# Optimization experiments

Measured on AMD Instinct MI355X. Metric: run time of the kernel, lower is better.

The kernel has to match this reference:

```python
"""Hybrid bidirectional encoder layer (Hymba-style parallel head groups) for two request batches.

Each layer: RMSNorm -> one combined input projection whose columns are split between
(A) a bidirectional order-2 Hyena gated long convolution (512 channels) and
(B) a bidirectional mLSTM matrix memory (4 heads x 128), outputs concatenated -> one output
projection -> residual; then RMSNorm -> gated MLP with centred depthwise conv (width 3) -> residual.
A final RMSNorm follows the trunk.

Inputs : x_prompt (BATCH, SEQ, D_MODEL), x_sample (DEC_BATCH, DEC_SEQ, D_MODEL), weights.
Outputs: (y_prompt (BATCH, SEQ, D_MODEL), y_sample (DEC_BATCH, DEC_SEQ, D_MODEL)).
"""
import math
import jax, jax.numpy as jnp
from jax import lax

D_MODEL = 1024
BATCH = 4
SEQ = 8192
DEPTH = 1
DEC_BATCH = 16
DEC_SEQ = 4096

MIX_WIDTH = D_MODEL
HY_WIDTH = MIX_WIDTH // 2
ML_WIDTH = MIX_WIDTH - HY_WIDTH
ML_HEADS = 4
ML_HEAD_DIM = ML_WIDTH // ML_HEADS
ML_CHUNK = 64
HY_ORDER = 2
HY_EMB = 33
HY_BANDS = (HY_EMB - 1) // 2
HY_FILTER_HIDDEN = 64
HY_DECAY_TARGET = 1e-2
HY_FAST_DECAY_PCT = 0.3
HY_SLOW_DECAY_PCT = 1.5
HY_MAX_DECAY = math.log(HY_DECAY_TARGET) / HY_FAST_DECAY_PCT
HY_MIN_DECAY = math.log(HY_DECAY_TARGET) / HY_SLOW_DECAY_PCT
D_FF = 2816
EPS = 1e-6

OFF_Q = 3 * HY_WIDTH
OFF_K = OFF_Q + ML_WIDTH
OFF_V = OFF_K + ML_WIDTH
OFF_O = OFF_V + ML_WIDTH
OFF_G = OFF_O + ML_WIDTH
N_GATE = 4 * ML_HEADS
P_IN = OFF_G + N_GATE
CONV_CH = OFF_V


F32 = jnp.float32


def rmsnorm(x, g):
    xf = x.astype(F32)
    y = xf * lax.rsqrt(jnp.mean(jnp.square(xf), axis=-1, keepdims=True) + EPS)
    return (y * g.astype(F32)).astype(x.dtype)


def dwconv3(x, w, b):
    xp = jnp.pad(x, ((0, 0), (1, 1), (0, 0)))
    return xp[:, :-2] * w[0] + xp[:, 1:-1] * w[1] + xp[:, 2:] * w[2] + b


def hyena_filter_spectrum(L, w1, b1, fr1, w2, b2, fr2, w3):
    t = jnp.linspace(0.0, 1.0, L, dtype=F32)[:, None]
    freqs = jnp.linspace(1e-4, HY_BANDS - 1, HY_BANDS, dtype=F32)
    ang = (2.0 * math.pi / L) * jnp.arange(L, dtype=F32)[:, None] * freqs[None, :]
    z = jnp.concatenate([t, jnp.cos(ang), -jnp.sin(ang)], axis=-1)
    h = jnp.sin(fr1.astype(F32) * (z @ w1.astype(F32) + b1.astype(F32)))
    h = jnp.sin(fr2.astype(F32) * (h @ w2.astype(F32) + b2.astype(F32)))
    h = (h @ w3.astype(F32)).reshape(L, 2, HY_ORDER, HY_WIDTH)
    deltas = jnp.abs(jnp.linspace(HY_MIN_DECAY, HY_MAX_DECAY, HY_WIDTH, dtype=F32))
    h = h * jnp.exp(-t * deltas)[:, None, None, :]
    kern = jnp.concatenate([h[:, 0], jnp.zeros((1, HY_ORDER, HY_WIDTH), F32), h[:0:-1, 1]], axis=0)
    kern = kern * lax.rsqrt(jnp.sum(jnp.square(kern), axis=0, keepdims=True))
    return jnp.fft.rfft(kern, axis=0)


def hyena_mix(x1, x2, v, kspec, bias):
    L = v.shape[1]
    bias = bias.astype(F32)

    def long_conv(z, ks, d):
        zf = jnp.fft.rfft(z, n=2 * L, axis=1)
        return jnp.fft.irfft(zf * ks[None], n=2 * L, axis=1)[:, :L] + d * z

    z = x1.astype(F32) * long_conv(v.astype(F32), kspec[:, 0], bias[0])
    return x2.astype(F32) * long_conv(z, kspec[:, 1], bias[1])


def mlstm_chunkwise(q, k, v, ig, fg):
    B, H, S, DH = q.shape
    NC = S // ML_CHUNK
    q = q.reshape(B, H, NC, ML_CHUNK, DH)
    k = k.reshape(B, H, NC, ML_CHUNK, DH)
    v = v.reshape(B, H, NC, ML_CHUNK, DH)
    ig = ig.reshape(B, H, NC, ML_CHUNK)
    b = jnp.cumsum(jax.nn.log_sigmoid(fg).reshape(B, H, NC, ML_CHUNK), axis=-1)
    b_last = b[..., -1]
    a = b_last[..., None] - b + ig
    m_loc = jnp.max(a, axis=-1)
    w_loc = jnp.exp(a - m_loc[..., None])
    kw = k * w_loc[..., None]
    C_loc = jnp.einsum('bhcsk,bhcsv->bhckv', kw, v)
    n_loc = jnp.sum(kw, axis=3)

    def step(carry, xs):
        C, n, m = carry
        C_l, n_l, m_l, bl = xs
        m_new = jnp.maximum(bl + m, m_l)
        s_old = jnp.exp(bl + m - m_new)
        s_loc = jnp.exp(m_l - m_new)
        C_new = s_old[..., None, None] * C + s_loc[..., None, None] * C_l
        n_new = s_old[..., None] * n + s_loc[..., None] * n_l
        return (C_new, n_new, m_new), (C, n, m)

    init = (jnp.zeros((B, H, DH, DH), F32), jnp.zeros((B, H, DH), F32), jnp.zeros((B, H), F32))
    xs = (jnp.moveaxis(C_loc, 2, 0), jnp.moveaxis(n_loc, 2, 0),
          jnp.moveaxis(m_loc, 2, 0), jnp.moveaxis(b_last, 2, 0))
    _, (C_prev, n_prev, m_prev) = lax.scan(step, init, xs)
    m_prev = jnp.transpose(m_prev, (1, 2, 0))

    g = b + m_prev[..., None]
    D = b[..., :, None] - b[..., None, :] + ig[..., None, :]
    mask = jnp.tril(jnp.ones((ML_CHUNK, ML_CHUNK), dtype=bool))
    D = jnp.where(mask, D, -jnp.inf)
    m_t = jnp.maximum(g, jnp.max(D, axis=-1))
    Sm = jnp.einsum('bhctd,bhcsd->bhcts', q, k) * jnp.exp(D - m_t[..., None])
    inter = jnp.exp(g - m_t)
    num = inter[..., None] * jnp.einsum('bhctk,cbhkv->bhctv', q, C_prev) \
        + jnp.einsum('bhcts,bhcsv->bhctv', Sm, v)
    den = inter * jnp.einsum('bhctk,cbhk->bhct', q, n_prev) + jnp.sum(Sm, axis=-1)
    h = num / jnp.maximum(jnp.abs(den), jnp.exp(-m_t))[..., None]
    return h.reshape(B, H, S, DH)


def mlstm_bidir(q, k, v, gates):
    B, S = q.shape[0], q.shape[1]
    g = gates.reshape(B, S, 4, ML_HEADS).transpose(2, 0, 3, 1)
    q, k, v = (a.transpose(0, 2, 1, 3) for a in (q, k, v))
    flip = lambda a: jnp.flip(a, axis=2)
    h_f = mlstm_chunkwise(q, k, v, g[0], g[1])
    h_b = flip(mlstm_chunkwise(flip(q), flip(k), flip(v), flip(g[2]), flip(g[3])))
    return (h_f + h_b).transpose(0, 2, 1, 3)


def encoder_layer(x, norm1_g, w_in, conv_w, conv_b, gate_b, filt_w1, filt_b1, filt_freq1,
                  filt_w2, filt_b2, filt_freq2, filt_w3, hy_bias, ml_norm_g, w_out,
                  norm2_g, w_up, ffn_conv_w, ffn_conv_b, w_down):
    B, S, _ = x.shape
    h = rmsnorm(x, norm1_g)
    proj = h @ w_in
    cp = dwconv3(proj[..., :CONV_CH], conv_w, conv_b)
    x1 = cp[..., :HY_WIDTH]
    x2 = cp[..., HY_WIDTH:2 * HY_WIDTH]
    hv = cp[..., 2 * HY_WIDTH:OFF_Q]
    kspec = hyena_filter_spectrum(S, filt_w1, filt_b1, filt_freq1, filt_w2, filt_b2, filt_freq2, filt_w3)
    y_hy = hyena_mix(x1, x2, hv, kspec, hy_bias).astype(x.dtype)
    q = jax.nn.silu(cp[..., OFF_Q:OFF_K].astype(F32)).reshape(B, S, ML_HEADS, ML_HEAD_DIM)
    k = (jax.nn.silu(cp[..., OFF_K:OFF_V].astype(F32)) * (ML_HEAD_DIM ** -0.5)).reshape(B, S, ML_HEADS, ML_HEAD_DIM)
    v = proj[..., OFF_V:OFF_O].astype(F32).reshape(B, S, ML_HEADS, ML_HEAD_DIM)
    o = jax.nn.sigmoid(proj[..., OFF_O:OFF_G].astype(F32))
    gates = proj[..., OFF_G:].astype(F32) + gate_b.astype(F32)
    hm = mlstm_bidir(q, k, v, gates)
    hm = hm * lax.rsqrt(jnp.mean(jnp.square(hm), axis=-1, keepdims=True) + EPS)
    hm = hm.reshape(B, S, ML_WIDTH) * ml_norm_g.astype(F32)
    y_ml = (o * hm).astype(x.dtype)
    x = x + jnp.concatenate([y_hy, y_ml], axis=-1) @ w_out
    h = rmsnorm(x, norm2_g)
    u = dwconv3(h @ w_up, ffn_conv_w, ffn_conv_b)
    val, gate = u[..., :D_FF], u[..., D_FF:]
    return x + (jax.nn.silu(gate) * val) @ w_down


def trunk(x, layer_params, final_g):
    for l in range(DEPTH):
        x = encoder_layer(x, *[p[l] for p in layer_params])
    return rmsnorm(x, final_g)


def setup_inputs(seed: int = 0) -> dict:
    key = jax.random.key(seed)
    ks = jax.random.split(key, 28)
    nrm = lambda k, shape, scale: jax.random.normal(k, shape, F32) * scale
    is_f = jnp.array([0.0, 1.0, 0.0, 1.0], F32)[None, :, None]
    gate_b = jnp.where(is_f > 0,
                       3.0 + 3.0 * jax.random.uniform(ks[5], (DEPTH, 4, ML_HEADS), F32),
                       0.1 * jax.random.normal(ks[6], (DEPTH, 4, ML_HEADS), F32)).reshape(DEPTH, N_GATE)
    return {
        "x_prompt": nrm(ks[0], (BATCH, SEQ, D_MODEL), 1.0),
        "x_sample": nrm(ks[1], (DEC_BATCH, DEC_SEQ, D_MODEL), 1.0),
        "norm1_g": 1.0 + nrm(ks[2], (DEPTH, D_MODEL), 0.02),
        "w_in": nrm(ks[3], (DEPTH, D_MODEL, P_IN), D_MODEL ** -0.5),
        "conv_w": nrm(ks[4], (DEPTH, 3, CONV_CH), 3 ** -0.5),
        "conv_b": nrm(ks[7], (DEPTH, CONV_CH), 0.02),
        "gate_b": gate_b,
        "filt_w1": nrm(ks[8], (DEPTH, HY_EMB, HY_FILTER_HIDDEN), HY_EMB ** -0.5),
        "filt_b1": nrm(ks[9], (DEPTH, HY_FILTER_HIDDEN), 0.1),
        "filt_freq1": 1.0 + nrm(ks[10], (DEPTH, HY_FILTER_HIDDEN), 0.1),
        "filt_w2": nrm(ks[11], (DEPTH, HY_FILTER_HIDDEN, HY_FILTER_HIDDEN), HY_FILTER_HIDDEN ** -0.5),
        "filt_b2": nrm(ks[12], (DEPTH, HY_FILTER_HIDDEN), 0.1),
        "filt_freq2": 1.0 + nrm(ks[13], (DEPTH, HY_FILTER_HIDDEN), 0.1),
        "filt_w3": nrm(ks[14], (DEPTH, HY_FILTER_HIDDEN, 2 * HY_ORDER * HY_WIDTH), HY_FILTER_HIDDEN ** -0.5),
        "hy_bias": nrm(ks[15], (DEPTH, HY_ORDER, HY_WIDTH), 0.1),
        "ml_norm_g": 1.0 + nrm(ks[16], (DEPTH, ML_WIDTH), 0.02),
        "w_out": nrm(ks[17], (DEPTH, MIX_WIDTH, D_MODEL), MIX_WIDTH ** -0.5),
        "norm2_g": 1.0 + nrm(ks[18], (DEPTH, D_MODEL), 0.02),
        "w_up": nrm(ks[19], (DEPTH, D_MODEL, 2 * D_FF), D_MODEL ** -0.5),
        "ffn_conv_w": nrm(ks[20], (DEPTH, 3, 2 * D_FF), 3 ** -0.5),
        "ffn_conv_b": nrm(ks[21], (DEPTH, 2 * D_FF), 0.02),
        "w_down": nrm(ks[22], (DEPTH, D_FF, D_MODEL), D_FF ** -0.5),
        "final_g": 1.0 + nrm(ks[23], (D_MODEL,), 0.02),
    }


def reference(x_prompt, x_sample, norm1_g, w_in, conv_w, conv_b, gate_b, filt_w1, filt_b1,
              filt_freq1, filt_w2, filt_b2, filt_freq2, filt_w3, hy_bias, ml_norm_g, w_out,
              norm2_g, w_up, ffn_conv_w, ffn_conv_b, w_down, final_g):
    layer_params = (norm1_g, w_in, conv_w, conv_b, gate_b, filt_w1, filt_b1, filt_freq1,
                    filt_w2, filt_b2, filt_freq2, filt_w3, hy_bias, ml_norm_g, w_out,
                    norm2_g, w_up, ffn_conv_w, ffn_conv_b, w_down)
    y_prompt = trunk(x_prompt, layer_params, final_g)
    y_sample = trunk(x_sample, layer_params, final_g)
    return (y_prompt, y_sample)
```

## Files before the change

kernel.hip:

```cpp
#include <hip/hip_runtime.h>
#include <hip/hip_cooperative_groups.h>
#include <cstdio>
#include <cstdint>
namespace cg = cooperative_groups;

#define LAS __attribute__((address_space(3)))
typedef unsigned short bf16_t;
typedef short bf16x8 __attribute__((ext_vector_type(8)));
typedef short bf16x4 __attribute__((ext_vector_type(4)));
typedef float f32x4 __attribute__((ext_vector_type(4)));
typedef float f32x2 __attribute__((ext_vector_type(2)));
typedef unsigned u32x4 __attribute__((ext_vector_type(4)));
typedef unsigned u32x2 __attribute__((ext_vector_type(2)));

constexpr int MTOK = 98304, MPR = 32768, DM = 1024, NP1 = 3584, PIN = 3600, FF = 2816, FF2 = 5632;
constexpr size_t MiB = 1u << 20;
constexpr size_t HXN = (size_t)MTOK * 512;
constexpr size_t WS_CTL = 0;
constexpr size_t WS_W1T = 1 * MiB;
constexpr size_t WS_W2T = 8 * MiB;
constexpr size_t WS_W3T = 10 * MiB;
constexpr size_t WS_W4T = 21 * MiB;
constexpr size_t WS_HID = 27 * MiB;
constexpr size_t WS_GATES = 30 * MiB;
constexpr size_t WS_R1 = 36 * MiB;
constexpr size_t R1_PAD_ROWS = 256;
constexpr size_t WS_HX = 232 * MiB;
constexpr size_t WS_QKVO = 520 * MiB;
constexpr size_t WS_ACT = WS_HX;
constexpr size_t WS_YH = 904 * MiB;
constexpr size_t WS_H2U = 761 * MiB;
constexpr size_t WS_BAR = 512 * 1024;
constexpr size_t WS_SS2 = 560 * 1024;
constexpr size_t WS_SS = 4096;
constexpr size_t WS_END = 1000 * MiB;
static_assert(WS_H2U >= WS_ACT + (size_t)MTOK * FF * 2 + 2048 && WS_H2U + (size_t)(MTOK + 1024) * 2048 <= WS_END, "ws map");
static_assert(WS_R1 + (R1_PAD_ROWS + MTOK + 1024) * 2048 <= WS_HX, "ws map");
static_assert(WS_ACT + (size_t)MTOK * FF * 2 <= WS_YH, "ws map");
constexpr size_t OUT_SPEC0 = 0;
constexpr size_t OUT_SPEC1 = 128 * MiB;
constexpr size_t OUT_HF = 192 * MiB;
constexpr size_t OUT_HB = 288 * MiB;
constexpr size_t OUT_TAPS = OUT_HF;

constexpr int LDS_BYTES = 150528;

__device__ __forceinline__ unsigned pk2(float lo, float hi) { unsigned r; asm("v_cvt_pk_bf16_f32 %0, %1, %2" : "=v"(r) : "v"(lo), "v"(hi)); return r; }
__device__ __forceinline__ unsigned f2bf(float f) { return pk2(f, f) & 0xffffu; }
__device__ __forceinline__ float bflo(unsigned w) { return __builtin_bit_cast(float, w << 16); }
__device__ __forceinline__ float bfhi(unsigned w) { return __builtin_bit_cast(float, w & 0xffff0000u); }
__device__ __forceinline__ float bf1(bf16_t b) { return __builtin_bit_cast(float, ((unsigned)b) << 16); }
__device__ __forceinline__ int opaque_tid() { int t = (int)__builtin_amdgcn_workitem_id_x(); asm volatile("" : "+v"(t)); return t; }
__device__ __forceinline__ float xshfl(float v, int src) { return __builtin_bit_cast(float, __builtin_amdgcn_ds_bpermute(src << 2, __builtin_bit_cast(int, v))); }
__device__ __forceinline__ float xshfl_xor(float v, int m) { return xshfl(v, (opaque_tid() & 63) ^ m); }
__device__ __forceinline__ float wave_sum(float v) {
#pragma unroll
// ... 216 lines not shown
            }
#pragma unroll
            for (int m = 0; m < 4; ++m) {
                const int row = row0 + ai * 128 + m * 16;
                float* o = out + (size_t)row * DM + col0;
                bf16_t* hb = H2U + (size_t)row * DM + col0;
                float s = 0.f;
#pragma unroll
                for (int bj = 0; bj < 2; ++bj) {
                    const f32x4 v0 = xr4[m][bj][0] + acc[ai][bj][m][0], v1 = xr4[m][bj][1] + acc[ai][bj][m][1];
                    *(f32x4*)(o + bj * 128) = v0; *(f32x4*)(o + bj * 128 + 4) = v1;
                    s += (v0.x * v0.x + v0.y * v0.y) + (v0.z * v0.z + v0.w * v0.w) + (v1.x * v1.x + v1.y * v1.y) + (v1.z * v1.z + v1.w * v1.w);
                    const f32x4 h0 = v0 * gv[bj][0], h1 = v1 * gv[bj][1];
                    u32x4 w; w.x = cvt_pk_bf16(h0[0], h0[1]); w.y = cvt_pk_bf16(h0[2], h0[3]); w.z = cvt_pk_bf16(h1[0], h1[1]); w.w = cvt_pk_bf16(h1[2], h1[3]);
                    *(u32x4*)(hb + bj * 128) = w;
                }
                s += xshfl_xor(s, 16); s += xshfl_xor(s, 32);
                if (fq == 0) atomicAdd(SS + row, s);
            }
        }
    }
};
struct EpiG4 {
    static constexpr bool PERM = true;
    const float* xmid; bf16_t* OB; float* SS2;
    __device__ __forceinline__ void operator()(f32x4 (&acc)[2][2][4][2], const Unit& u, int wr_, int wc_, int fr_, int fq_) const {
        const int tid_e = opaque_tid(), wid_e = __builtin_amdgcn_readfirstlane(tid_e >> 6), wr = wid_e >> 2, wc = wid_e & 3, fr = tid_e & 15, fq = (tid_e & 63) >> 4; (void)wr_; (void)wc_; (void)fr_; (void)fq_;
        const int row0 = u.pm * 256 + wr * 64 + fr, col0 = u.pn * 256 + wc * 32 + 8 * fq;
#pragma unroll
        for (int ai = 0; ai < 2; ++ai) {
            f32x4 xr4[4][2][2];
#pragma unroll
            for (int m = 0; m < 4; ++m) {
                const float* o = xmid + (size_t)(row0 + ai * 128 + m * 16) * DM + col0;
#pragma unroll
                for (int bj = 0; bj < 2; ++bj) { xr4[m][bj][0] = *(const f32x4*)(o + bj * 128); xr4[m][bj][1] = *(const f32x4*)(o + bj * 128 + 4); }
            }
#pragma unroll
            for (int m = 0; m < 4; ++m) {
                const int row = row0 + ai * 128 + m * 16;
                bf16_t* ob = OB + (size_t)row * DM + col0;
                float s = 0.f;
#pragma unroll
                for (int bj = 0; bj < 2; ++bj) {
                    const f32x4 v0 = xr4[m][bj][0] + acc[ai][bj][m][0], v1 = xr4[m][bj][1] + acc[ai][bj][m][1];
                    s += (v0.x * v0.x + v0.y * v0.y) + (v0.z * v0.z + v0.w * v0.w) + (v1.x * v1.x + v1.y * v1.y) + (v1.z * v1.z + v1.w * v1.w);
                    u32x4 w; w.x = cvt_pk_bf16(v0[0], v0[1]); w.y = cvt_pk_bf16(v0[2], v0[3]); w.z = cvt_pk_bf16(v1[0], v1[1]); w.w = cvt_pk_bf16(v1[2], v1[3]);
                    *(u32x4*)(ob + bj * 128) = w;
                }
                s += xshfl_xor(s, 16); s += xshfl_xor(s, 32);
                if (fq == 0) atomicAdd(SS2 + row, s);
            }
        }
    }
};
__device__ __forceinline__ float dpp_row_shr1(float x) { return __builtin_bit_cast(float, __builtin_amdgcn_update_dpp(0, __builtin_bit_cast(int, x), 0x111, 0xf, 0xf, false)); }
__device__ __forceinline__ float dpp_row_shl1(float x) { return __builtin_bit_cast(float, __builtin_amdgcn_update_dpp(0, __builtin_bit_cast(int, x), 0x101, 0xf, 0xf, false)); }
__device__ __forceinline__ bool seq_start(int g) { return g < MPR ? ((g & 8191) == 0) : ((g & 4095) == 0); }
struct EpiG3 {
    static constexpr bool PERM = true;
    const float* cw; const float* cb; bf16_t* ACT; const float* SS;
    __device__ __forceinline__ void operator()(f32x4 (&acc)[2][2][4][2], const Unit& u, int wr_, int wc_, int fr_, int fq_) const {
        const int tid_e = opaque_tid(), wid_e = __builtin_amdgcn_readfirstlane(tid_e >> 6), wr = wid_e >> 2, wc = wid_e & 3, fr = tid_e & 15, fq = (tid_e & 63) >> 4; (void)wr_; (void)wc_; (void)fr_; (void)fq_;
        const int gbase = u.pm * 252 + wr * 126 + 8 * fr - 1;
        const int ch0 = u.pn * 128 + wc * 32 + 8 * fq;
        {
            const float* sp = SS + gbase;
            float rs[8];
#pragma unroll
            for (int i = 0; i < 8; ++i) rs[i] = sp[i];
#pragma unroll
            for (int i = 0; i < 8; ++i) {
                const float r = rsqrtf(rs[i] * (1.f / DM) + 1e-6f);
#pragma unroll
// ... 28 lines not shown
                    const float ng = (i == 7) ? Gn : acc[(i + 1 > 7 ? 7 : i + 1) >> 2][1][(i + 1 > 7 ? 7 : i + 1) & 3][n][e];
                    const bool sti = seq_start(gbase + i), eni = seq_start(gbase + i + 1);
                    const float cv = wv1 * cvv + bv + (sti ? 0.f : wv0 * pv) + (eni ? 0.f : wv2 * nv);
                    const float cgt = wg1 * cgg + bg + (sti ? 0.f : wg0 * pg) + (eni ? 0.f : wg2 * ng);
                    acc[i >> 2][0][i & 3][n][e] = cv * cgt * fsigmoid(cgt);
                    pv = cvv; pg = cgg;
                }
                dep = acc[1][0][3][n][e];
            }
#pragma unroll
        for (int i = 0; i < 8; ++i) {
            const int li = 8 * fr + i, g = gbase + i;
            if (li >= 1 && li <= 126 && g < MTOK) {
                const f32x4 v0 = acc[i >> 2][0][i & 3][0], v1 = acc[i >> 2][0][i & 3][1];
                u32x4 w; w.x = cvt_pk_bf16(v0[0], v0[1]); w.y = cvt_pk_bf16(v0[2], v0[3]); w.z = cvt_pk_bf16(v1[0], v1[1]); w.w = cvt_pk_bf16(v1[2], v1[3]);
                *(u32x4*)(ACT + (size_t)g * FF + ch0) = w;
            }
        }
    }
};
}

__device__ __forceinline__ int padidx(int p) { return p + ((p >> 6) << 2); }
__device__ __forceinline__ float cos16(int k) { switch (k & 7) { case 0: return 1.f; case 1: return 0.92387953251f; case 2: return 0.70710678119f; case 3: return 0.38268343237f; case 4: return 0.f; case 5: return -0.38268343237f; case 6: return -0.70710678119f; default: return -0.92387953251f; } }
__device__ __forceinline__ float sin16(int k) { switch (k & 7) { case 0: return 0.f; case 1: return 0.38268343237f; case 2: return 0.70710678119f; case 3: return 0.92387953251f; case 4: return 1.f; case 5: return 0.92387953251f; case 6: return 0.70710678119f; default: return 0.38268343237f; } }
template <int R> __device__ __forceinline__ constexpr int bitrev_r(int i) { int r = 0; for (int b = 1, c = R >> 1; b < R; b <<= 1, c >>= 1) if (i & b) r |= c; return r; }
typedef f32x2 cplx;
__device__ __forceinline__ cplx cmul(cplx a, cplx w) { const cplx sw = __builtin_shufflevector(a, a, 1, 0); return a * (cplx){w.x, w.x} + sw * (cplx){-w.y, w.y}; }
__device__ __forceinline__ cplx cmulc(cplx a, cplx w) { const cplx sw = __builtin_shufflevector(a, a, 1, 0); return a * (cplx){w.x, w.x} + sw * (cplx){w.y, -w.y}; }
template <int R, bool ZH> __device__ __forceinline__ void reg_fft_fwd(cplx (&x)[R]) {
#pragma unroll
    for (int half = R / 2; half >= 1; half >>= 1) {
#pragma unroll
        for (int i = 0; i < R; ++i) {
            if ((i & half) == 0) {
                const int j = i + half, k16 = (i & (half - 1)) * 8 / half;
                const cplx a = x[i], b = x[j];
                cplx d;
                if (ZH && half == R / 2) { d = a; } else { x[i] = a + b; d = a - b; }
                if (k16 == 0) x[j] = d;
                else if (k16 == 4) { cplx t; t.x = d.y; t.y = -d.x; x[j] = t; }
                else x[j] = cmulc(d, (cplx){cos16(k16), sin16(k16)});
            }
        }
    }
}
// ... 3 lines not shown
#pragma unroll
        for (int i = 0; i < R; ++i) {
            if ((i & half) == 0) {
                const int j = i + half, k16 = (i & (half - 1)) * 8 / half;
                const cplx a = x[i]; cplx b = x[j];
                if (k16 == 0) {}
                else if (k16 == 4) { cplx t; t.x = -b.y; t.y = b.x; b = t; }
                else b = cmul(b, (cplx){cos16(k16), sin16(k16)});
                x[i] = a + b;
                if (!(OH && half == R / 2)) x[j] = a - b;
            }
        }
    }
}
template <int R> __device__ __forceinline__ void tw_powers(cplx w1, cplx (&P)[R]) {
    P[0] = (cplx){1.f, 0.f}; P[1] = w1;
    if (R > 2) { P[2] = cmul(w1, w1); P[3] = cmul(P[2], w1); }
    if (R > 4) { P[4] = cmul(P[2], P[2]); P[5] = cmul(P[4], w1); P[6] = cmul(P[3], P[3]); P[7] = cmul(P[4], P[3]); }
    if (R > 8) { P[8] = cmul(P[4], P[4]); P[9] = cmul(P[8], w1); P[10] = cmul(P[5], P[5]); P[11] = cmul(P[8], P[3]); P[12] = cmul(P[6], P[6]); P[13] = cmul(P[8], P[5]); P[14] = cmul(P[7], P[7]); P[15] = cmul(P[8], P[7]); }
}
template <int R, bool INV, bool NOTW, bool HALF, int MBLK, int NN, int NZ = 1> __device__ __forceinline__ void fft_pass(LAS cplx* Z, const LAS cplx* TW) {
    constexpr int s = MBLK / R;
    constexpr int ZSTR = NN + NN / 16;
#define FOFF(k) ((k) * s + ((((k) * s) >> 6) << 2))
    constexpr int TSH = 16384 / MBLK;
    for (int t = opaque_tid(); t < NN / R; t += 512) {
        const int j = t % s, b0 = (t / s) * MBLK + j;
        LAS cplx* zp = Z + padidx(b0);
        cplx x[NZ][R]; cplx P[R];
        if (!INV) {
#pragma unroll
            for (int z = 0; z < NZ; ++z) {
#pragma unroll
                for (int k = 0; k < (HALF ? R / 2 : R); ++k) x[z][k] = zp[z * ZSTR + FOFF(k)];
                if (HALF) {
#pragma unroll
                    for (int k = R / 2; k < R; ++k) x[z][k] = (cplx){0.f, 0.f};
                }
            }
            if (!NOTW) tw_powers<R>(TW[j * TSH], P);
#pragma unroll
            for (int z = 0; z < NZ; ++z) {
                reg_fft_fwd<R, HALF>(x[z]);
#pragma unroll
                for (int i = 0; i < R; ++i) { const int q = bitrev_r<R>(i); zp[z * ZSTR + FOFF(q)] = (NOTW || q == 0) ? x[z][i] : cmulc(x[z][i], P[q]); }
            }
        } else {
#pragma unroll
            for (int z = 0; z < NZ; ++z)
#pragma unroll
                for (int i = 0; i < R; ++i) { const int q = bitrev_r<R>(i); x[z][i] = zp[z * ZSTR + FOFF(q)]; }
// ... 11 lines not shown
        }
    }
    LBAR();
}
template <int NN> __device__ __forceinline__ void fft_fwd_full(LAS cplx* Z, const LAS cplx* TW) {
    fft_pass<16, false, false, false, NN, NN>(Z, TW); fft_pass<16, false, false, false, NN / 16, NN>(Z, TW); fft_pass<16, false, false, false, NN / 256, NN>(Z, TW);
    fft_pass<NN / 4096, false, true, false, NN / 4096, NN>(Z, TW);
}
template <int NN, int NZ> __device__ __forceinline__ void fft_conv(LAS cplx* Z, const LAS cplx* TW, const cplx* const (&Kp)[NZ]) {
    constexpr int R4 = NN / 4096, NIT = NN / R4 / 512, ZSTR = NN + NN / 16;
    const int tid = opaque_tid();
    f32x4 kk[NZ][NIT][R4 / 2];
#pragma unroll
    for (int z = 0; z < NZ; ++z)
#pragma unroll
        for (int i = 0; i < NIT; ++i)
#pragma unroll
            for (int h = 0; h < R4 / 2; ++h) kk[z][i][h] = *(const f32x4*)(Kp[z] + R4 * (tid + 512 * i) + 2 * h);
    fft_pass<16, false, false, true, NN, NN, NZ>(Z, TW); fft_pass<16, false, false, false, NN / 16, NN, NZ>(Z, TW); fft_pass<16, false, false, false, NN / 256, NN, NZ>(Z, TW);
#pragma unroll
    for (int z = 0; z < NZ; ++z)
#pragma unroll
        for (int i = 0; i < NIT; ++i) {
            LAS cplx* zp = Z + z * ZSTR + padidx(R4 * (tid + 512 * i));
            cplx x[R4], kc[R4];
#pragma unroll
            for (int h = 0; h < R4 / 2; ++h) { const f32x4 v = *(const LAS f32x4*)(zp + 2 * h); x[2 * h] = (cplx){v.x, v.y}; x[2 * h + 1] = (cplx){v.z, v.w}; kc[2 * h] = (cplx){kk[z][i][h].x, kk[z][i][h].y}; kc[2 * h + 1] = (cplx){kk[z][i][h].z, kk[z][i][h].w}; }
            reg_fft_fwd<R4, false>(x);
#pragma unroll
            for (int q = 0; q < R4; ++q) x[q] = cmul(x[q], kc[bitrev_r<R4>(q)]);
            reg_fft_inv<R4, false>(x);
#pragma unroll
            for (int h = 0; h < R4 / 2; ++h) { f32x4 v; v.x = x[2 * h].x; v.y = x[2 * h].y; v.z = x[2 * h + 1].x; v.w = x[2 * h + 1].y; *(LAS f32x4*)(zp + 2 * h) = v; }
        }
    LBAR();
    fft_pass<16, true, false, false, NN / 256, NN, NZ>(Z, TW); fft_pass<16, true, false, false, NN / 16, NN, NZ>(Z, TW); fft_pass<16, true, false, true, NN, NN, NZ>(Z, TW);
}
__device__ __forceinline__ void tw_init(LAS cplx* TW) {
    for (int j = opaque_tid(); j < 1024; j += 512) { const float r = (float)j * (1.0f / 16384.0f); cplx w; w.x = __builtin_amdgcn_cosf(r); w.y = __builtin_amdgcn_sinf(r); TW[j] = w; }
}

constexpr int FFT_LDS = (16384 + 1024) * 8;
constexpr int FFT_AUX = FFT_LDS;
constexpr int FFT_TW = FFT_LDS + 544;

__device__ __forceinline__ void taps_item(LAS unsigned char* lds, int it, const float* HID, const float* w3, unsigned char* outb) {
    const int tid = opaque_tid();
// ... 2 lines not shown
    const int L = lsel ? 4096 : 8192, t = tt * 512 + tid;
    LAS float* W = (LAS float*)lds;
    LBAR();
    for (int i = tid; i < 4096; i += 512) { const int j = i >> 6, c = i & 63; W[c * 64 + j] = w3[(size_t)j * 2048 + ct * 64 + c]; }
    f32x4 h[16];
    const f32x4* hr = (const f32x4*)(HID + ((lsel ? (size_t)8192 : 0) + t) * 64);
#pragma unroll
    for (int q = 0; q < 16; ++q) h[q] = hr[q];
    LBAR();
    float* dst = (float*)(outb + OUT_TAPS) + (lsel ? (size_t)2048 * 8192 : 0) + (size_t)(ct * 64) * L + t;
#pragma unroll 2
    for (int c = 0; c < 64; ++c) {
        float d0 = 0.f, d1 = 0.f;
#pragma unroll
        for (int q = 0; q < 16; ++q) { const f32x4 w = *(const LAS f32x4*)(W + c * 64 + 4 * q); d0 += h[q].x * w.x + h[q].z * w.z; d1 += h[q].y * w.y + h[q].w * w.w; }
        dst[(size_t)c * L] = d0 + d1;
    }
}

__device__ __forceinline__ void spectrum_item(LAS unsigned char* lds, int item, const float* hy_bias, unsigned char* outb) {
    const int tid = opaque_tid();
    const int lsel = item >> 10, order = (item >> 9) & 1, ch = item & 511;
    const int L = lsel ? 4096 : 8192, N = 2 * L;
    LAS f32x2* Z = (LAS f32x2*)lds; LAS cplx* TW = (LAS cplx*)(lds + FFT_TW); tw_init(TW);
    LAS float* aux = (LAS float*)(lds + FFT_AUX);
    const float* TF = (const float*)(outb + OUT_TAPS) + (lsel ? (size_t)2048 * 8192 : 0) + (size_t)(order * 512 + ch) * L;
    const float* TB = TF + (size_t)1024 * L;
    LBAR();
    const float delta = 3.0701134573253945f + (float)ch * ((15.350567286626973f - 3.0701134573253945f) / 511.0f);
    float ss = 0.f;
    for (int t0 = tid; t0 < L; t0 += 8 * 512) {
        float tf[8], tb[8];
#pragma unroll
        for (int i = 0; i < 8; ++i) { tf[i] = TF[t0 + 512 * i]; tb[i] = TB[t0 + 512 * i]; }
#pragma unroll
        for (int i = 0; i < 8; ++i) {
            const int t = t0 + 512 * i;
            const float dec = __expf(-((float)t / (float)(L - 1)) * delta);
            const float hf = tf[i] * dec, hb = tb[i] * dec;
            f32x2 o; o.y = 0.f; o.x = hf; Z[padidx(t)] = o; ss += hf * hf;
            if (t >= 1) { o.x = hb; Z[padidx(N - t)] = o; ss += hb * hb; }
        }
    }
    if (tid == 0) { f32x2 o; o.x = 0.f; o.y = 0.f; Z[padidx(L)] = o; }
    ss = wave_sum(ss);
    if ((tid & 63) == 0) aux[128 + (tid >> 6)] = ss;
    LBAR();
    float tot = 0.f;
#pragma unroll
    for (int w = 0; w < 8; ++w) tot += aux[128 + w];
    const float invN = 1.0f / (float)N;
    const float scale = rsqrtf(tot) * invN;
    for (int p = tid; p < N; p += 512) { f32x2 z = Z[padidx(p)]; z.x *= scale; if (p == 0) z.x += hy_bias[order * 512 + ch] * invN; Z[padidx(p)] = z; }
    LBAR();
    if (lsel) fft_fwd_full<8192>(Z, TW); else fft_fwd_full<16384>(Z, TW);
    f32x2* dst = (f32x2*)(outb + (lsel ? OUT_SPEC1 : OUT_SPEC0)) + (size_t)(order * 512 + ch) * N;
    for (int p = tid; p < N; p += 512) dst[p] = Z[padidx(p)];
    LBAR();
}

struct Raw8 { u32x4 raw; float left, right; };
__device__ __forceinline__ Raw8 load_raw8(const bf16_t* base, int n0, int L) {
    Raw8 r; r.raw = *(const u32x4*)(base + n0);
    r.left = n0 > 0 ? bf1(base[n0 - 1]) : 0.f; r.right = (n0 + 8 < L) ? bf1(base[n0 + 8]) : 0.f; return r;
}
__device__ __forceinline__ void conv_raw8(const Raw8& r, float w0, float w1, float w2, float b, float (&out)[8]) {
    float x[10]; x[0] = r.left; x[9] = r.right;
    x[1] = bflo(r.raw.x); x[2] = bfhi(r.raw.x); x[3] = bflo(r.raw.y); x[4] = bfhi(r.raw.y); x[5] = bflo(r.raw.z); x[6] = bfhi(r.raw.z); x[7] = bflo(r.raw.w); x[8] = bfhi(r.raw.w);
#pragma unroll
    for (int e = 0; e < 8; ++e) out[e] = w0 * x[e] + w1 * x[e + 1] + w2 * x[e + 2] + b;
}
template <int NN, int NZ> __device__ __forceinline__ void hyena_body(LAS unsigned char* lds, int pair, int ch0, const bf16_t* HX, bf16_t* YH, const float* conv_w, const float* conv_b, const unsigned char* outb) {
    constexpr int L = NN / 2, NIT = L / 8 / 512, lsel = (NN == 8192), ZSTR = NN + NN / 16;
    const int tid = opaque_tid();
    size_t sb[NZ][2];
    const cplx* K1[NZ]; const cplx* K2[NZ];
#pragma unroll
    for (int z = 0; z < NZ; ++z) {
        const int ch = ch0 + z;
#pragma unroll
        for (int bb = 0; bb < 2; ++bb) { const int b = 2 * pair + bb; sb[z][bb] = lsel ? ((size_t)MPR * 512 + ((size_t)b * 512 + ch) * 4096) : (((size_t)b * 512 + ch) * 8192); }
        K1[z] = (const f32x2*)(outb + (lsel ? OUT_SPEC1 : OUT_SPEC0)) + (size_t)ch * NN; K2[z] = K1[z] + (size_t)512 * NN;
    }
    LAS f32x2* Z = (LAS f32x2*)lds; LAS cplx* TW = (LAS cplx*)(lds + FFT_TW);
    const bf16_t* X1 = HX; const bf16_t* X2 = HX + HXN; const bf16_t* XV = HX + 2 * HXN;
    Raw8 rv[NZ][NIT][2], rx[NZ][NIT][2];
#pragma unroll
    for (int z = 0; z < NZ; ++z)
#pragma unroll
        for (int i = 0; i < NIT; ++i)
#pragma unroll
            for (int bb = 0; bb < 2; ++bb) { rv[z][i][bb] = load_raw8(XV + sb[z][bb], 8 * (tid + 512 * i), L); rx[z][i][bb] = load_raw8(X1 + sb[z][bb], 8 * (tid + 512 * i), L); }
    tw_init(TW);
#pragma unroll
    for (int z = 0; z < NZ; ++z) {
        const int ch = ch0 + z;
        const float w0 = conv_w[1024 + ch], w1 = conv_w[2560 + 1024 + ch], w2 = conv_w[2 * 2560 + 1024 + ch], bc = conv_b[1024 + ch];
#pragma unroll
        for (int i = 0; i < NIT; ++i) {
            const int n0 = 8 * (tid + 512 * i); float a[8], c[8];
            conv_raw8(rv[z][i][0], w0, w1, w2, bc, a); conv_raw8(rv[z][i][1], w0, w1, w2, bc, c);
#pragma unroll
            for (int e = 0; e < 4; ++e) { f32x4 o; o.x = a[2 * e]; o.y = c[2 * e]; o.z = a[2 * e + 1]; o.w = c[2 * e + 1]; *(LAS f32x4*)(Z + z * ZSTR + padidx(n0) + 2 * e) = o; }
        }
    }
    LBAR();
    fft_conv<NN, NZ>(Z, TW, K1);
#pragma unroll
    for (int z = 0; z < NZ; ++z) {
        const int ch = ch0 + z;
        const float w0 = conv_w[ch], w1 = conv_w[2560 + ch], w2 = conv_w[2 * 2560 + ch], bc = conv_b[ch];
#pragma unroll
        for (int i = 0; i < NIT; ++i) {
            const int n0 = 8 * (tid + 512 * i); float a[8], c[8];
            conv_raw8(rx[z][i][0], w0, w1, w2, bc, a); conv_raw8(rx[z][i][1], w0, w1, w2, bc, c);
#pragma unroll
            for (int e = 0; e < 4; ++e) { LAS f32x4* zp4 = (LAS f32x4*)(Z + z * ZSTR + padidx(n0) + 2 * e); const f32x4 y = *zp4; f32x4 o; o.x = a[2 * e] * y.x; o.y = c[2 * e] * y.y; o.z = a[2 * e + 1] * y.z; o.w = c[2 * e + 1] * y.w; *zp4 = o; }
        }
#pragma unroll
        for (int i = 0; i < NIT; ++i)
#pragma unroll
            for (int bb = 0; bb < 2; ++bb) rx[z][i][bb] = load_raw8(X2 + sb[z][bb], 8 * (tid + 512 * i), L);
    }
    LBAR();
    fft_conv<NN, NZ>(Z, TW, K2);
#pragma unroll
    for (int z = 0; z < NZ; ++z) {
        const int ch = ch0 + z;
        const float w0 = conv_w[512 + ch], w1 = conv_w[2560 + 512 + ch], w2 = conv_w[2 * 2560 + 512 + ch], bc = conv_b[512 + ch];
#pragma unroll
        for (int i = 0; i < NIT; ++i) {
            const int n0 = 8 * (tid + 512 * i); float a[8], c[8];
            conv_raw8(rx[z][i][0], w0, w1, w2, bc, a); conv_raw8(rx[z][i][1], w0, w1, w2, bc, c);
            float ya[8], yc[8];
#pragma unroll
            for (int e = 0; e < 4; ++e) { const f32x4 y = *(const LAS f32x4*)(Z + z * ZSTR + padidx(n0) + 2 * e); ya[2 * e] = a[2 * e] * y.x; yc[2 * e] = c[2 * e] * y.y; ya[2 * e + 1] = a[2 * e + 1] * y.z; yc[2 * e + 1] = c[2 * e + 1] * y.w; }
            u32x4 wa, wc2;
            wa.x = pk2(ya[0], ya[1]); wa.y = pk2(ya[2], ya[3]); wa.z = pk2(ya[4], ya[5]); wa.w = pk2(ya[6], ya[7]);
            wc2.x = pk2(yc[0], yc[1]); wc2.y = pk2(yc[2], yc[3]); wc2.z = pk2(yc[4], yc[5]); wc2.w = pk2(yc[6], yc[7]);
            *(u32x4*)(YH + sb[z][0] + n0) = wa; *(u32x4*)(YH + sb[z][1] + n0) = wc2;
        }
    }
    LBAR();
}
constexpr int HY_ITEMS = 1024 + 2048;
__device__ __forceinline__ void hyena_item(LAS unsigned char* lds, int item, const bf16_t* HX, bf16_t* YH, const float* conv_w, const float* conv_b, const unsigned char* outb) {
    if (item < 1024) hyena_body<16384, 1>(lds, item >> 9, item & 511, HX, YH, conv_w, conv_b, outb);
    else { const int r = 2 * (item - 1024); hyena_body<8192, 2>(lds, r >> 9, r & 511, HX, YH, conv_w, conv_b, outb); }
}

#define DPPF(oldv, x, ctrl, rmask) __builtin_bit_cast(float, __builtin_amdgcn_update_dpp(__builtin_bit_cast(int, (float)(oldv)), __builtin_bit_cast(int, (x)), (ctrl), (rmask), 0xf, false))
__device__ __forceinline__ float scan_add64(float x) {
    x += DPPF(0.f, x, 0x111, 0xf); x += DPPF(0.f, x, 0x112, 0xf); x += DPPF(0.f, x, 0x114, 0xf); x += DPPF(0.f, x, 0x118, 0xf);
    x += DPPF(0.f, x, 0x142, 0xa); x += DPPF(0.f, x, 0x143, 0xc); return x;
}
__device__ __forceinline__ float scan_max64(float x) {
    const float ninf = -__builtin_inff();
    x = fmaxf(x, DPPF(ninf, x, 0x111, 0xf)); x = fmaxf(x, DPPF(ninf, x, 0x112, 0xf)); x = fmaxf(x, DPPF(ninf, x, 0x114, 0xf)); x = fmaxf(x, DPPF(ninf, x, 0x118, 0xf));
    x = fmaxf(x, DPPF(ninf, x, 0x142, 0xa)); x = fmaxf(x, DPPF(ninf, x, 0x143, 0xc)); return x;
// ... 209 lines not shown
        u32x4 o; o.x = pk2(s[0 * 33], s[1 * 33]); o.y = pk2(s[2 * 33], s[3 * 33]); o.z = pk2(s[4 * 33], s[5 * 33]); o.w = pk2(s[6 * 33], s[7 * 33]);
        *(u32x4*)(WT + (size_t)(dst_row0 + n) * K + k0 + 8 * c) = o; }
    LDS_WAIT(); asm volatile("" ::: "memory");
}

__global__ void __launch_bounds__(512, 2) fwd_kernel(Args a) {
    extern __shared__ __attribute__((aligned(16))) unsigned char lds_raw[];
    LAS unsigned char* lds = (LAS unsigned char*)lds_raw;
    cg::grid_group grid = cg::this_grid();
#define PHASE_IDS const int tid = opaque_tid(), lane = tid & 63, wave = __builtin_amdgcn_readfirstlane(tid >> 6); const int gw = blockIdx.x * 8 + wave, NGW = G * 8; (void)lane; (void)gw; (void)NGW; (void)tid
    const int G = gridDim.x;
    LAS unsigned* bst = (LAS unsigned*)(lds + LDS_BYTES - 32);
    if (opaque_tid() == 0) { bst[0] = 0u; bst[1] = 0u; }
    __syncthreads();
    const XcdBarrier xbar = xcd_barrier_post((unsigned*)(a.ws + WS_BAR), (volatile LAS unsigned*)bst);
#define GSYNC() xcd_barrier(xbar)
    unsigned char* ws = a.ws; unsigned char* outb = (unsigned char*)a.out;
    unsigned* ctl = (unsigned*)(ws + WS_CTL);
    bf16_t* W1T = (bf16_t*)(ws + WS_W1T); bf16_t* W2T = (bf16_t*)(ws + WS_W2T); bf16_t* W3T = (bf16_t*)(ws + WS_W3T); bf16_t* W4T = (bf16_t*)(ws + WS_W4T);
    float* HID = (float*)(ws + WS_HID); float* GATES = (float*)(ws + WS_GATES);
    bf16_t* R1 = (bf16_t*)(ws + WS_R1) + R1_PAD_ROWS * 1024;
    bf16_t* YH = (bf16_t*)(ws + WS_YH); bf16_t* HX = (bf16_t*)(ws + WS_HX); bf16_t* QKVO = (bf16_t*)(ws + WS_QKVO); bf16_t* ACT = (bf16_t*)(ws + WS_ACT);
    const float* xp = a.in[0]; const float* xs = a.in[1];
    bf16_t* H2U = (bf16_t*)(ws + WS_H2U); float* SS = (float*)(ws + WS_SS); float* SS2 = (float*)(ws + WS_SS2);

    {
        PHASE_IDS;
        if (blockIdx.x == 0 && tid == 0) { ctl[0] = 0u; }
        for (int i = blockIdx.x * 512 + tid - 1; i < MTOK + 512; i += G * 512) SS[i] = 0.f;
        for (int i = blockIdx.x * 512 + tid; i < MTOK; i += G * 512) SS2[i] = 0.f;
#ifdef REP_P0
        for (int rep_ = 0; rep_ < 2; ++rep_) {
#endif
        LAS float* scr = (LAS float*)(lds + wave * 8448);
        constexpr int I1 = 16 * 112, I2 = 16 * 32, I3 = 16 * 176, I4 = 44 * 32;
        for (int it = gw; it < I1 + I2 + I3 + I4; it += NGW) {
            int r = it;
            if (r < I1) { const int kb = r / 112, nb = r % 112; transpose_item(a.in[3], PIN, 1024, W1T, 32 * nb, 32 * nb, 64 * kb, scr, lane); continue; } r -= I1;
            if (r < I2) { const int kb = r / 32, nb = r % 32; transpose_item(a.in[16], 1024, 1024, W2T, 32 * nb, 32 * nb, 64 * kb, scr, lane); continue; } r -= I2;
            if (r < I3) { const int kb = r / 176, nb = r % 176; const int n0 = 32 * nb; const int gate = n0 >= FF, cc = gate ? n0 - FF : n0; const int drow = (cc >> 7) * 256 + gate * 128 + (cc & 127);
                transpose_item(a.in[18], FF2, 1024, W3T, n0, drow, 64 * kb, scr, lane); continue; } r -= I3;
            { const int kb = r / 32, nb = r % 32; transpose_item(a.in[21], 1024, FF, W4T, 32 * nb, 32 * nb, 64 * kb, scr, lane); }
        }
        __syncthreads();
        LAS float* GWl = (LAS float*)(lds + 69632);
        for (int i = tid; i < 16 * 1024; i += 512) { const int k = i >> 4, gt = i & 15; GWl[gt * 1024 + k] = a.in[3][(size_t)k * PIN + NP1 + gt]; }
        __syncthreads();
        f32x4 g1[4];
#pragma unroll
        for (int j = 0; j < 4; ++j) g1[j] = ((const f32x4*)a.in[2])[lane + 64 * j];
        f32x4 nx[2][4];
#define P0_LOAD(mm) do { _Pragma("unroll") for (int r_ = 0; r_ < 2; ++r_) { const int mr_ = (mm) + r_; const float* xrow_ = mr_ < MPR ? xp + (size_t)mr_ * DM : xs + (size_t)(mr_ - MPR) * DM; \
            _Pragma("unroll") for (int j_ = 0; j_ < 4; ++j_) nx[r_][j_] = ((const f32x4*)xrow_)[lane + 64 * j_]; } } while (0)
// ... 208 lines not shown
#ifdef REP_G2
        pg8::gemm_phase<pg8::EpiG2, pg8::StaticOrder, true, true>(lds, g, S, E); GSYNC();
#endif
        pg8::gemm_phase<pg8::EpiG2, pg8::StaticOrder, true, true>(lds, g, S, E);
    }
    GSYNC();

    {
        PHASE_IDS;
        pg8::Gemm g{H2U, W3T, 1024, 252, -1, 4, 1, 126};
        pg8::StaticOrder S; S.init(391, 22, G, (int)blockIdx.x);
        pg8::EpiG3 E{a.in[19], a.in[20], ACT, SS};
#ifdef REP_G3
        pg8::gemm_phase<pg8::EpiG3, pg8::StaticOrder, true, true>(lds, g, S, E); GSYNC();
#endif
        pg8::gemm_phase<pg8::EpiG3, pg8::StaticOrder, true, true>(lds, g, S, E);
    }
    GSYNC();

    {
        PHASE_IDS;
        pg8::Gemm g{ACT, W4T, FF, 256, 0, 128, 0, 0};
        pg8::StaticOrder S; S.init(MTOK / 256, 4, G, (int)blockIdx.x);
        pg8::EpiG4 E{a.out, R1, SS2};
        pg8::gemm_phase<pg8::EpiG4, pg8::StaticOrder, true, true>(lds, g, S, E);
    }
    GSYNC();

    {
        PHASE_IDS;
        f32x4 gf[4];
#pragma unroll
        for (int j = 0; j < 4; ++j) gf[j] = ((const f32x4*)a.in[22])[lane + 64 * j];
        unsigned long long nx[4]; float nss = 0.f;
        if (gw < MTOK) {
#pragma unroll
            for (int j = 0; j < 4; ++j) nx[j] = ((const unsigned long long*)(R1 + (size_t)gw * DM))[lane + 64 * j];
            nss = SS2[gw];
        }
        for (int m = gw; m < MTOK; m += NGW) {
            unsigned long long v[4];
#pragma unroll
            for (int j = 0; j < 4; ++j) v[j] = nx[j];
            const float rs = rsqrtf(nss * (1.f / DM) + 1e-6f);
            if (m + NGW < MTOK) {
#pragma unroll
                for (int j = 0; j < 4; ++j) nx[j] = ((const unsigned long long*)(R1 + (size_t)(m + NGW) * DM))[lane + 64 * j];
                nss = SS2[m + NGW];
            }
            float* xrow = a.out + (size_t)m * DM;
#pragma unroll
            for (int j = 0; j < 4; ++j) {
                const unsigned lo = (unsigned)v[j], hi = (unsigned)(v[j] >> 32);
                f32x4 o; o.x = bflo(lo); o.y = bfhi(lo); o.z = bflo(hi); o.w = bfhi(hi);
                ((f32x4*)xrow)[lane + 64 * j] = o * rs * gf[j];
            }
        }
    }
}

extern "C" void kernel_launch(void* const* d_in, const int* in_sizes, int n_in, void* d_out, int out_size, void* d_ws, size_t ws_size, hipStream_t stream) {
    static int grid = 0;
    if (grid == 0) {
        int dev = 0, cus = 0, per_cu = 0;
        (void)hipGetDevice(&dev);
        (void)hipDeviceGetAttribute(&cus, hipDeviceAttributeMultiprocessorCount, dev);
        (void)hipFuncSetAttribute((const void*)fwd_kernel, hipFuncAttributeMaxDynamicSharedMemorySize, LDS_BYTES);
        (void)hipOccupancyMaxActiveBlocksPerMultiprocessor(&per_cu, (const void*)fwd_kernel, 512, LDS_BYTES);
        (void)hipGetLastError();
        grid = cus > 0 ? cus : 256;
        if (n_in != 23 || ws_size < WS_END) fprintf(stderr, "kernel_launch: unexpected n_in %d / ws %zu\n", n_in, ws_size);
    }
    (void)hipMemsetAsync((char*)d_ws + WS_BAR, 0, 16384, stream);
    Args a{};
    for (int i = 0; i < 23; ++i) a.in[i] = (const float*)d_in[i];
    a.out = (float*)d_out; a.ws = (unsigned char*)d_ws;
    void* args[] = {&a};
    hipError_t e = hipLaunchCooperativeKernel((void*)fwd_kernel, dim3(grid), dim3(512), args, LDS_BYTES, stream);
    if (e != hipSuccess) fprintf(stderr, "cooperative launch failed: %s (grid %d)\n", hipGetErrorString(e), grid);
// ... 2 lines not shown
```

Measured before the change: 4.309 ms.

## Unfuse final RMSNorm stats from down-proj epilogue and retune FFT LDS padding for N=8192

The down-projection epilogue now writes only the fp32 residual sum back to the output, dropping the bf16 copy and the per-row sum-of-squares atomics. The final RMSNorm phase instead reloads each fp32 row, computes its own wave reduction, then normalises in place. The zeroing of the SS2 buffer is removed. Separately, the FFT LDS padding for the 8192-point case changes to 2 pad slots every 32 elements instead of 4 every 64, aiming to reduce bank conflicts. The net effect trades the atomics and bf16 traffic for an extra fp32 read in the final phase.

```diff
diff --git a/kernel.hip b/kernel.hip
--- a/kernel.hip
+++ b/kernel.hip
@@ -31,7 +31,6 @@
 constexpr size_t WS_YH = 904 * MiB;
 constexpr size_t WS_H2U = 761 * MiB;
 constexpr size_t WS_BAR = 512 * 1024;
-constexpr size_t WS_SS2 = 560 * 1024;
 constexpr size_t WS_SS = 4096;
 constexpr size_t WS_END = 1000 * MiB;
 static_assert(WS_H2U >= WS_ACT + (size_t)MTOK * FF * 2 + 2048 && WS_H2U + (size_t)(MTOK + 1024) * 2048 <= WS_END, "ws map");
@@ -294,34 +293,29 @@
     }
 };
 struct EpiG4 {
-    static constexpr bool PERM = true;
-    const float* xmid; bf16_t* OB; float* SS2;
+    static constexpr bool PERM = false;
+    float* out;
     __device__ __forceinline__ void operator()(f32x4 (&acc)[2][2][4][2], const Unit& u, int wr_, int wc_, int fr_, int fq_) const {
         const int tid_e = opaque_tid(), wid_e = __builtin_amdgcn_readfirstlane(tid_e >> 6), wr = wid_e >> 2, wc = wid_e & 3, fr = tid_e & 15, fq = (tid_e & 63) >> 4; (void)wr_; (void)wc_; (void)fr_; (void)fq_;
-        const int row0 = u.pm * 256 + wr * 64 + fr, col0 = u.pn * 256 + wc * 32 + 8 * fq;
+        const int row0 = u.pm * 256 + wr * 64 + fr, col0 = u.pn * 256 + wc * 32 + 4 * fq;
 #pragma unroll
         for (int ai = 0; ai < 2; ++ai) {
             f32x4 xr4[4][2][2];
 #pragma unroll
             for (int m = 0; m < 4; ++m) {
-                const float* o = xmid + (size_t)(row0 + ai * 128 + m * 16) * DM + col0;
-#pragma unroll
-                for (int bj = 0; bj < 2; ++bj) { xr4[m][bj][0] = *(const f32x4*)(o + bj * 128); xr4[m][bj][1] = *(const f32x4*)(o + bj * 128 + 4); }
+                const float* o = out + (size_t)(row0 + ai * 128 + m * 16) * DM + col0;
+#pragma unroll
+                for (int bj = 0; bj < 2; ++bj)
+#pragma unroll
+                    for (int n = 0; n < 2; ++n) xr4[m][bj][n] = *(const f32x4*)(o + bj * 128 + n * 16);
             }
 #pragma unroll
             for (int m = 0; m < 4; ++m) {
-                const int row = row0 + ai * 128 + m * 16;
-                bf16_t* ob = OB + (size_t)row * DM + col0;
-                float s = 0.f;
-#pragma unroll
-                for (int bj = 0; bj < 2; ++bj) {
-                    const f32x4 v0 = xr4[m][bj][0] + acc[ai][bj][m][0], v1 = xr4[m][bj][1] + acc[ai][bj][m][1];
-                    s += (v0.x * v0.x + v0.y * v0.y) + (v0.z * v0.z + v0.w * v0.w) + (v1.x * v1.x + v1.y * v1.y) + (v1.z * v1.z + v1.w * v1.w);
-                    u32x4 w; w.x = cvt_pk_bf16(v0[0], v0[1]); w.y = cvt_pk_bf16(v0[2], v0[3]); w.z = cvt_pk_bf16(v1[0], v1[1]); w.w = cvt_pk_bf16(v1[2], v1[3]);
-                    *(u32x4*)(ob + bj * 128) = w;
-                }
-                s += xshfl_xor(s, 16); s += xshfl_xor(s, 32);
-                if (fq == 0) atomicAdd(SS2 + row, s);
+                float* o = out + (size_t)(row0 + ai * 128 + m * 16) * DM + col0;
+#pragma unroll
+                for (int bj = 0; bj < 2; ++bj)
+#pragma unroll
+                    for (int n = 0; n < 2; ++n) *(f32x4*)(o + bj * 128 + n * 16) = xr4[m][bj][n] + acc[ai][bj][m][n];
             }
         }
     }
@@ -396,6 +390,7 @@
 }
 
 __device__ __forceinline__ int padidx(int p) { return p + ((p >> 6) << 2); }
+template <int NN> __device__ __forceinline__ int padidxN(int p) { return NN == 8192 ? p + ((p >> 5) << 1) : p + ((p >> 6) << 2); }
 __device__ __forceinline__ float cos16(int k) { switch (k & 7) { case 0: return 1.f; case 1: return 0.92387953251f; case 2: return 0.70710678119f; case 3: return 0.38268343237f; case 4: return 0.f; case 5: return -0.38268343237f; case 6: return -0.70710678119f; default: return -0.92387953251f; } }
 __device__ __forceinline__ float sin16(int k) { switch (k & 7) { case 0: return 0.f; case 1: return 0.38268343237f; case 2: return 0.70710678119f; case 3: return 0.92387953251f; case 4: return 1.f; case 5: return 0.92387953251f; case 6: return 0.70710678119f; default: return 0.38268343237f; } }
 template <int R> __device__ __forceinline__ constexpr int bitrev_r(int i) { int r = 0; for (int b = 1, c = R >> 1; b < R; b <<= 1, c >>= 1) if (i & b) r |= c; return r; }
@@ -445,11 +440,11 @@
 template <int R, bool INV, bool NOTW, bool HALF, int MBLK, int NN, int NZ = 1> __device__ __forceinline__ void fft_pass(LAS cplx* Z, const LAS cplx* TW) {
     constexpr int s = MBLK / R;
     constexpr int ZSTR = NN + NN / 16;
-#define FOFF(k) ((k) * s + ((((k) * s) >> 6) << 2))
+#define FOFF(k) (NN == 8192 ? ((k) * s + ((((k) * s) >> 5) << 1)) : ((k) * s + ((((k) * s) >> 6) << 2)))
     constexpr int TSH = 16384 / MBLK;
     for (int t = opaque_tid(); t < NN / R; t += 512) {
         const int j = t % s, b0 = (t / s) * MBLK + j;
-        LAS cplx* zp = Z + padidx(b0);
+        LAS cplx* zp = Z + padidxN<NN>(b0);
         cplx x[NZ][R]; cplx P[R];
         if (!INV) {
 #pragma unroll
@@ -507,7 +502,7 @@
     for (int z = 0; z < NZ; ++z)
 #pragma unroll
         for (int i = 0; i < NIT; ++i) {
-            LAS cplx* zp = Z + z * ZSTR + padidx(R4 * (tid + 512 * i));
+            LAS cplx* zp = Z + z * ZSTR + padidxN<NN>(R4 * (tid + 512 * i));
             cplx x[R4], kc[R4];
 #pragma unroll
             for (int h = 0; h < R4 / 2; ++h) { const f32x4 v = *(const LAS f32x4*)(zp + 2 * h); x[2 * h] = (cplx){v.x, v.y}; x[2 * h + 1] = (cplx){v.z, v.w}; kc[2 * h] = (cplx){kk[z][i][h].x, kk[z][i][h].y}; kc[2 * h + 1] = (cplx){kk[z][i][h].z, kk[z][i][h].w}; }
@@ -556,6 +551,7 @@
     const int tid = opaque_tid();
     const int lsel = item >> 10, order = (item >> 9) & 1, ch = item & 511;
     const int L = lsel ? 4096 : 8192, N = 2 * L;
+#define PADL(p_) (lsel ? padidxN<8192>(p_) : padidxN<16384>(p_))
     LAS f32x2* Z = (LAS f32x2*)lds; LAS cplx* TW = (LAS cplx*)(lds + FFT_TW); tw_init(TW);
     LAS float* aux = (LAS float*)(lds + FFT_AUX);
     const float* TF = (const float*)(outb + OUT_TAPS) + (lsel ? (size_t)2048 * 8192 : 0) + (size_t)(order * 512 + ch) * L;
@@ -572,11 +568,11 @@
             const int t = t0 + 512 * i;
             const float dec = __expf(-((float)t / (float)(L - 1)) * delta);
             const float hf = tf[i] * dec, hb = tb[i] * dec;
-            f32x2 o; o.y = 0.f; o.x = hf; Z[padidx(t)] = o; ss += hf * hf;
-            if (t >= 1) { o.x = hb; Z[padidx(N - t)] = o; ss += hb * hb; }
-        }
-    }
-    if (tid == 0) { f32x2 o; o.x = 0.f; o.y = 0.f; Z[padidx(L)] = o; }
+            f32x2 o; o.y = 0.f; o.x = hf; Z[PADL(t)] = o; ss += hf * hf;
+            if (t >= 1) { o.x = hb; Z[PADL(N - t)] = o; ss += hb * hb; }
+        }
+    }
+    if (tid == 0) { f32x2 o; o.x = 0.f; o.y = 0.f; Z[PADL(L)] = o; }
     ss = wave_sum(ss);
     if ((tid & 63) == 0) aux[128 + (tid >> 6)] = ss;
     LBAR();
@@ -585,13 +581,14 @@
     for (int w = 0; w < 8; ++w) tot += aux[128 + w];
     const float invN = 1.0f / (float)N;
     const float scale = rsqrtf(tot) * invN;
-    for (int p = tid; p < N; p += 512) { f32x2 z = Z[padidx(p)]; z.x *= scale; if (p == 0) z.x += hy_bias[order * 512 + ch] * invN; Z[padidx(p)] = z; }
+    for (int p = tid; p < N; p += 512) { f32x2 z = Z[PADL(p)]; z.x *= scale; if (p == 0) z.x += hy_bias[order * 512 + ch] * invN; Z[PADL(p)] = z; }
     LBAR();
     if (lsel) fft_fwd_full<8192>(Z, TW); else fft_fwd_full<16384>(Z, TW);
     f32x2* dst = (f32x2*)(outb + (lsel ? OUT_SPEC1 : OUT_SPEC0)) + (size_t)(order * 512 + ch) * N;
-    for (int p = tid; p < N; p += 512) dst[p] = Z[padidx(p)];
+    for (int p = tid; p < N; p += 512) dst[p] = Z[PADL(p)];
     LBAR();
 }
+#undef PADL
 
 struct Raw8 { u32x4 raw; float left, right; };
 __device__ __forceinline__ Raw8 load_raw8(const bf16_t* base, int n0, int L) {
@@ -635,7 +632,7 @@
             const int n0 = 8 * (tid + 512 * i); float a[8], c[8];
             conv_raw8(rv[z][i][0], w0, w1, w2, bc, a); conv_raw8(rv[z][i][1], w0, w1, w2, bc, c);
 #pragma unroll
-            for (int e = 0; e < 4; ++e) { f32x4 o; o.x = a[2 * e]; o.y = c[2 * e]; o.z = a[2 * e + 1]; o.w = c[2 * e + 1]; *(LAS f32x4*)(Z + z * ZSTR + padidx(n0) + 2 * e) = o; }
+            for (int e = 0; e < 4; ++e) { f32x4 o; o.x = a[2 * e]; o.y = c[2 * e]; o.z = a[2 * e + 1]; o.w = c[2 * e + 1]; *(LAS f32x4*)(Z + z * ZSTR + padidxN<NN>(n0) + 2 * e) = o; }
         }
     }
     LBAR();
@@ -649,7 +646,7 @@
             const int n0 = 8 * (tid + 512 * i); float a[8], c[8];
             conv_raw8(rx[z][i][0], w0, w1, w2, bc, a); conv_raw8(rx[z][i][1], w0, w1, w2, bc, c);
 #pragma unroll
-            for (int e = 0; e < 4; ++e) { LAS f32x4* zp4 = (LAS f32x4*)(Z + z * ZSTR + padidx(n0) + 2 * e); const f32x4 y = *zp4; f32x4 o; o.x = a[2 * e] * y.x; o.y = c[2 * e] * y.y; o.z = a[2 * e + 1] * y.z; o.w = c[2 * e + 1] * y.w; *zp4 = o; }
+            for (int e = 0; e < 4; ++e) { LAS f32x4* zp4 = (LAS f32x4*)(Z + z * ZSTR + padidxN<NN>(n0) + 2 * e); const f32x4 y = *zp4; f32x4 o; o.x = a[2 * e] * y.x; o.y = c[2 * e] * y.y; o.z = a[2 * e + 1] * y.z; o.w = c[2 * e + 1] * y.w; *zp4 = o; }
         }
 #pragma unroll
         for (int i = 0; i < NIT; ++i)
@@ -668,7 +665,7 @@
             conv_raw8(rx[z][i][0], w0, w1, w2, bc, a); conv_raw8(rx[z][i][1], w0, w1, w2, bc, c);
             float ya[8], yc[8];
 #pragma unroll
-            for (int e = 0; e < 4; ++e) { const f32x4 y = *(const LAS f32x4*)(Z + z * ZSTR + padidx(n0) + 2 * e); ya[2 * e] = a[2 * e] * y.x; yc[2 * e] = c[2 * e] * y.y; ya[2 * e + 1] = a[2 * e + 1] * y.z; yc[2 * e + 1] = c[2 * e + 1] * y.w; }
+            for (int e = 0; e < 4; ++e) { const f32x4 y = *(const LAS f32x4*)(Z + z * ZSTR + padidxN<NN>(n0) + 2 * e); ya[2 * e] = a[2 * e] * y.x; yc[2 * e] = c[2 * e] * y.y; ya[2 * e + 1] = a[2 * e + 1] * y.z; yc[2 * e + 1] = c[2 * e + 1] * y.w; }
             u32x4 wa, wc2;
             wa.x = pk2(ya[0], ya[1]); wa.y = pk2(ya[2], ya[3]); wa.z = pk2(ya[4], ya[5]); wa.w = pk2(ya[6], ya[7]);
             wc2.x = pk2(yc[0], yc[1]); wc2.y = pk2(yc[2], yc[3]); wc2.z = pk2(yc[4], yc[5]); wc2.w = pk2(yc[6], yc[7]);
@@ -924,13 +921,12 @@
     bf16_t* R1 = (bf16_t*)(ws + WS_R1) + R1_PAD_ROWS * 1024;
     bf16_t* YH = (bf16_t*)(ws + WS_YH); bf16_t* HX = (bf16_t*)(ws + WS_HX); bf16_t* QKVO = (bf16_t*)(ws + WS_QKVO); bf16_t* ACT = (bf16_t*)(ws + WS_ACT);
     const float* xp = a.in[0]; const float* xs = a.in[1];
-    bf16_t* H2U = (bf16_t*)(ws + WS_H2U); float* SS = (float*)(ws + WS_SS); float* SS2 = (float*)(ws + WS_SS2);
+    bf16_t* H2U = (bf16_t*)(ws + WS_H2U); float* SS = (float*)(ws + WS_SS);
 
     {
         PHASE_IDS;
         if (blockIdx.x == 0 && tid == 0) { ctl[0] = 0u; }
         for (int i = blockIdx.x * 512 + tid - 1; i < MTOK + 512; i += G * 512) SS[i] = 0.f;
-        for (int i = blockIdx.x * 512 + tid; i < MTOK; i += G * 512) SS2[i] = 0.f;
 #ifdef REP_P0
         for (int rep_ = 0; rep_ < 2; ++rep_) {
 #endif
@@ -1185,7 +1181,7 @@
         PHASE_IDS;
         pg8::Gemm g{ACT, W4T, FF, 256, 0, 128, 0, 0};
         pg8::StaticOrder S; S.init(MTOK / 256, 4, G, (int)blockIdx.x);
-        pg8::EpiG4 E{a.out, R1, SS2};
+        pg8::EpiG4 E{a.out};
         pg8::gemm_phase<pg8::EpiG4, pg8::StaticOrder, true, true>(lds, g, S, E);
     }
     GSYNC();
@@ -1195,29 +1191,14 @@
         f32x4 gf[4];
 #pragma unroll
         for (int j = 0; j < 4; ++j) gf[j] = ((const f32x4*)a.in[22])[lane + 64 * j];
-        unsigned long long nx[4]; float nss = 0.f;
-        if (gw < MTOK) {
-#pragma unroll
-            for (int j = 0; j < 4; ++j) nx[j] = ((const unsigned long long*)(R1 + (size_t)gw * DM))[lane + 64 * j];
-            nss = SS2[gw];
-        }
         for (int m = gw; m < MTOK; m += NGW) {
-            unsigned long long v[4];
-#pragma unroll
-            for (int j = 0; j < 4; ++j) v[j] = nx[j];
-            const float rs = rsqrtf(nss * (1.f / DM) + 1e-6f);
-            if (m + NGW < MTOK) {
-#pragma unroll
-                for (int j = 0; j < 4; ++j) nx[j] = ((const unsigned long long*)(R1 + (size_t)(m + NGW) * DM))[lane + 64 * j];
-                nss = SS2[m + NGW];
-            }
             float* xrow = a.out + (size_t)m * DM;
-#pragma unroll
-            for (int j = 0; j < 4; ++j) {
-                const unsigned lo = (unsigned)v[j], hi = (unsigned)(v[j] >> 32);
-                f32x4 o; o.x = bflo(lo); o.y = bfhi(lo); o.z = bflo(hi); o.w = bfhi(hi);
-                ((f32x4*)xrow)[lane + 64 * j] = o * rs * gf[j];
-            }
+            f32x4 v[4]; float s = 0.f;
+#pragma unroll
+            for (int j = 0; j < 4; ++j) { v[j] = ((const f32x4*)xrow)[lane + 64 * j]; s += (v[j].x * v[j].x + v[j].y * v[j].y) + (v[j].z * v[j].z + v[j].w * v[j].w); }
+            const float rs = rsqrtf(wave_sum(s) * (1.f / DM) + 1e-6f);
+#pragma unroll
+            for (int j = 0; j < 4; ++j) ((f32x4*)xrow)[lane + 64 * j] = v[j] * rs * gf[j];
         }
     }
 }
```

After: 4.304 ms. No clear change (-0.1%).
